# Kernel tuning notes

Hardware: AMD Instinct MI355X
Metric: run time of the kernel (lower is better)

The kernel has to match this reference:

```python
"""Two consecutive layers of a hybrid autoregressive decoder trunk.

Per layer (pre-RMSNorm, plain residual adds):
  h = RMSNorm(x)
  one combined input projection h @ W_in, columns partitioned into
    [conv B | conv C | conv u | FoX q | FoX k | FoX v | FoX forget logits |
     SWA q | SWA k | SWA v | merge-gate logits (3 x D_MODEL)]
  branch 0: short gated convolution  B * conv3_causal(C * u)          (512 channels)
  branch 1: forgetting attention, logits + sum_{s<j<=t} log f_j      (8 heads x 64)
  branch 2: sliding-window (128) GQA with per-head sinks and the shared
            T5 relative-position bias                                (8 q / 2 kv heads x 64)
  each branch -> D_MODEL via its own projection P_b; merged as
  sum_b sigmoid(gate_b) * P_b(branch_b); then one output projection W_o.
  x += W_o(merged)
  x += CrossAttn(RMSNorm(x), RMSNorm(mem))   (4 heads into 256 memory tokens)
  x += SwiGLU(RMSNorm(x))
Final RMSNorm.
Inputs: x (BATCH, SEQ, D_MODEL), mem (BATCH, 256, D_MODEL). Output: (BATCH, SEQ, D_MODEL).
"""
import math
import jax
import jax.numpy as jnp
from jax import lax

D_MODEL = 1024
BATCH = 4
SEQ = 8192
DEPTH = 2

HEAD_DIM = 64
BRANCH_WIDTH = D_MODEL // 2
N_BRANCH = 3
CONV_WIDTH = BRANCH_WIDTH
CONV_K = 3
FOX_HEADS = BRANCH_WIDTH // HEAD_DIM
SWA_HEADS = BRANCH_WIDTH // HEAD_DIM
SWA_KV_HEADS = 2
SWA_GROUP = SWA_HEADS // SWA_KV_HEADS
WINDOW = 128
BLOCK = 128
N_BUCKETS = 32
MAX_DISTANCE = WINDOW
MEM_LEN = 256
X_HEADS = 4
X_HEAD_DIM = D_MODEL // X_HEADS
_FF_RAW = -(-8 * D_MODEL // 3)
D_FF = -(-_FF_RAW // 256) * 256
IN_COLS = (3 * CONV_WIDTH + 3 * FOX_HEADS * HEAD_DIM + FOX_HEADS
           + (SWA_HEADS + 2 * SWA_KV_HEADS) * HEAD_DIM + N_BRANCH * D_MODEL)
RMS_EPS = 1e-6
NEG_INF = -1e30


def rms_norm(x, g):
    xf = x.astype(jnp.float32)
    y = xf * lax.rsqrt(jnp.mean(xf * xf, axis=-1, keepdims=True) + RMS_EPS)
    return (y * g.astype(jnp.float32)).astype(x.dtype)


def split_proj(proj):
    sizes = ([CONV_WIDTH] * 3 + [FOX_HEADS * HEAD_DIM] * 3 + [FOX_HEADS]
             + [SWA_HEADS * HEAD_DIM, SWA_KV_HEADS * HEAD_DIM, SWA_KV_HEADS * HEAD_DIM]
             + [N_BRANCH * D_MODEL])
    parts, off = [], 0
    for s in sizes:
        parts.append(proj[..., off:off + s])
        off += s
    return parts


def short_conv_branch(gate_b, gate_c, u, conv_w):
    z = gate_c * u
    y = lax.conv_general_dilated(
        z, conv_w[:, None, :].astype(z.dtype), window_strides=(1,),
        padding=[(CONV_K - 1, 0)], dimension_numbers=('NWC', 'WIO', 'NWC'),
        feature_group_count=CONV_WIDTH)
    return gate_b * y


def fox_branch(q, k, v, f_logit, f_bias):
    b, s = q.shape[0], q.shape[1]
    nb = s // BLOCK
    q = q.reshape(b, s, FOX_HEADS, HEAD_DIM)
    k = k.reshape(b, s, FOX_HEADS, HEAD_DIM)
    v = v.reshape(b, s, FOX_HEADS, HEAD_DIM)
    log_f = jax.nn.log_sigmoid(f_logit.astype(jnp.float32) + f_bias.astype(jnp.float32))
    c = jnp.cumsum(log_f, axis=1)
    c_k = c.transpose(0, 2, 1)
    q_blocks = q.reshape(b, nb, BLOCK, FOX_HEADS, HEAD_DIM).transpose(1, 0, 2, 3, 4)
    c_blocks = c.reshape(b, nb, BLOCK, FOX_HEADS).transpose(1, 0, 2, 3)
    starts = jnp.arange(nb, dtype=jnp.int32) * BLOCK
    k_pos = jnp.arange(s, dtype=jnp.int32)
    scale = HEAD_DIM ** -0.5

    def one_block(args):
        qi, ci, start = args
        logits = jnp.einsum('bqhd,bkhd->bhqk', qi, k).astype(jnp.float32) * scale
        logits = logits + ci.transpose(0, 2, 1)[..., None] - c_k[:, :, None, :]
        q_pos = start + jnp.arange(BLOCK, dtype=jnp.int32)
        causal = k_pos[None, :] <= q_pos[:, None]
        logits = jnp.where(causal[None, None], logits, NEG_INF)
        p = jax.nn.softmax(logits, axis=-1)
        return jnp.einsum('bhqk,bkhd->bqhd', p.astype(v.dtype), v)

    out = lax.map(one_block, (q_blocks, c_blocks, starts))
    return out.transpose(1, 0, 2, 3, 4).reshape(b, s, FOX_HEADS * HEAD_DIM)


def t5_bucket(n):
    n = jnp.maximum(n, 0)
    max_exact = N_BUCKETS // 2
    large = max_exact + (
        jnp.log(jnp.maximum(n, 1).astype(jnp.float32) / max_exact)
        / math.log(MAX_DISTANCE / max_exact) * (N_BUCKETS - max_exact)).astype(jnp.int32)
    large = jnp.minimum(large, N_BUCKETS - 1)
    return jnp.where(n < max_exact, n, large)


def swa_sink_branch(q, k, v, rel_bias, sink):
    b, s = q.shape[0], q.shape[1]
    nb = s // BLOCK
    qb = q.reshape(b, nb, BLOCK, SWA_KV_HEADS, SWA_GROUP, HEAD_DIM)
    kb = k.reshape(b, nb, BLOCK, SWA_KV_HEADS, HEAD_DIM)
    vb = v.reshape(b, nb, BLOCK, SWA_KV_HEADS, HEAD_DIM)

    def band(t):
        prev = jnp.concatenate([jnp.zeros_like(t[:, :1]), t[:, :-1]], axis=1)
        return jnp.concatenate([prev, t], axis=2)

    k_band, v_band = band(kb), band(vb)
    tq = jnp.arange(BLOCK, dtype=jnp.int32)
    sk = jnp.arange(2 * BLOCK, dtype=jnp.int32)
    dist = BLOCK + tq[:, None] - sk[None, :]
    in_window = (dist >= 0) & (dist < WINDOW)
    key_pos = jnp.arange(nb, dtype=jnp.int32)[:, None] * BLOCK - BLOCK + sk[None, :]
    mask = in_window[None] & (key_pos >= 0)[:, None, :]
    bias = rel_bias.astype(jnp.float32)[t5_bucket(dist)]
    bias = bias.reshape(BLOCK, 2 * BLOCK, SWA_KV_HEADS, SWA_GROUP).transpose(2, 3, 0, 1)
    logits = jnp.einsum('bnqkgd,bnskd->bnkgqs', qb, k_band).astype(jnp.float32) * HEAD_DIM ** -0.5
    logits = jnp.where(mask[None, :, None, None], logits + bias, NEG_INF)
    sink_l = sink.astype(jnp.float32).reshape(SWA_KV_HEADS, SWA_GROUP)[None, None, :, :, None]
    m = jnp.maximum(logits.max(axis=-1), sink_l)
    p = jnp.exp(logits - m[..., None])
    denom = p.sum(axis=-1) + jnp.exp(sink_l - m)
    p = p / denom[..., None]
    out = jnp.einsum('bnkgqs,bnskd->bnqkgd', p.astype(v.dtype), v_band)
    return out.reshape(b, s, SWA_HEADS * HEAD_DIM)


def cross_attention(xn, mem_n, w_q, w_kv, w_o):
    b, s = xn.shape[0], xn.shape[1]
    q = (xn @ w_q).reshape(b, s, X_HEADS, X_HEAD_DIM)
    kv = mem_n @ w_kv
    k = kv[..., :X_HEADS * X_HEAD_DIM].reshape(b, -1, X_HEADS, X_HEAD_DIM)
    v = kv[..., X_HEADS * X_HEAD_DIM:].reshape(b, -1, X_HEADS, X_HEAD_DIM)
    logits = jnp.einsum('bshd,bmhd->bhsm', q, k).astype(jnp.float32) * X_HEAD_DIM ** -0.5
    p = jax.nn.softmax(logits, axis=-1)
    o = jnp.einsum('bhsm,bmhd->bshd', p.astype(v.dtype), v).reshape(b, s, X_HEADS * X_HEAD_DIM)
    return o @ w_o


def swiglu(xn, w_gate, w_up, w_down):
    return (jax.nn.silu(xn @ w_gate) * (xn @ w_up)) @ w_down


def setup_inputs(seed: int = 0) -> dict:
    key = jax.random.key(seed)
    ks = jax.random.split(key, 22)
    f32 = jnp.float32

    def nrm(k, shape, scale):
        return scale * jax.random.normal(k, shape, f32)

    def gain(k, shape):
        return 1.0 + 0.1 * jax.random.normal(k, shape, f32)

    return {
        "x": nrm(ks[0], (BATCH, SEQ, D_MODEL), 1.0),
        "mem": nrm(ks[1], (BATCH, MEM_LEN, D_MODEL), 1.0),
        "mix_norm_g": gain(ks[2], (DEPTH, D_MODEL)),
        "w_in": nrm(ks[3], (DEPTH, D_MODEL, IN_COLS), D_MODEL ** -0.5),
        "forget_bias": 4.0 + 0.5 * jax.random.normal(ks[4], (DEPTH, FOX_HEADS), f32),
        "conv_w": nrm(ks[5], (DEPTH, CONV_K, CONV_WIDTH), CONV_K ** -0.5),
        "sink": nrm(ks[6], (DEPTH, SWA_HEADS), 0.5),
        "w_branch": nrm(ks[7], (DEPTH, N_BRANCH, BRANCH_WIDTH, D_MODEL), BRANCH_WIDTH ** -0.5),
        "w_mix_out": nrm(ks[8], (DEPTH, D_MODEL, D_MODEL), D_MODEL ** -0.5),
        "rel_bias": nrm(ks[9], (N_BUCKETS, SWA_HEADS), 0.5),
        "xattn_norm_g": gain(ks[10], (DEPTH, D_MODEL)),
        "mem_norm_g": gain(ks[11], (DEPTH, D_MODEL)),
        "w_xq": nrm(ks[12], (DEPTH, D_MODEL, X_HEADS * X_HEAD_DIM), D_MODEL ** -0.5),
        "w_xkv": nrm(ks[13], (DEPTH, D_MODEL, 2 * X_HEADS * X_HEAD_DIM), D_MODEL ** -0.5),
        "w_xo": nrm(ks[14], (DEPTH, X_HEADS * X_HEAD_DIM, D_MODEL), (X_HEADS * X_HEAD_DIM) ** -0.5),
        "ffn_norm_g": gain(ks[15], (DEPTH, D_MODEL)),
        "w_ffn_gate": nrm(ks[16], (DEPTH, D_MODEL, D_FF), D_MODEL ** -0.5),
        "w_ffn_up": nrm(ks[17], (DEPTH, D_MODEL, D_FF), D_MODEL ** -0.5),
        "w_ffn_down": nrm(ks[18], (DEPTH, D_FF, D_MODEL), D_FF ** -0.5),
        "final_norm_g": gain(ks[19], (D_MODEL,)),
    }


def reference(x, mem, mix_norm_g, w_in, forget_bias, conv_w, sink, w_branch, w_mix_out,
              rel_bias, xattn_norm_g, mem_norm_g, w_xq, w_xkv, w_xo, ffn_norm_g,
              w_ffn_gate, w_ffn_up, w_ffn_down, final_norm_g):
    b, s = x.shape[0], x.shape[1]
    for l in range(DEPTH):
        h = rms_norm(x, mix_norm_g[l])
        (c_b, c_c, c_u, f_q, f_k, f_v, f_g, s_q, s_k, s_v, gate_logits) = split_proj(h @ w_in[l])
        y_conv = short_conv_branch(c_b, c_c, c_u, conv_w[l])
        y_fox = fox_branch(f_q, f_k, f_v, f_g, forget_bias[l])
        y_swa = swa_sink_branch(s_q, s_k, s_v, rel_bias, sink[l])
        gates = jax.nn.sigmoid(gate_logits.reshape(b, s, N_BRANCH, D_MODEL))
        merged = (gates[:, :, 0] * (y_conv @ w_branch[l, 0])
                  + gates[:, :, 1] * (y_fox @ w_branch[l, 1])
                  + gates[:, :, 2] * (y_swa @ w_branch[l, 2]))
        x = x + merged @ w_mix_out[l]
        x = x + cross_attention(rms_norm(x, xattn_norm_g[l]), rms_norm(mem, mem_norm_g[l]),
                                w_xq[l], w_xkv[l], w_xo[l])
        x = x + swiglu(rms_norm(x, ffn_norm_g[l]), w_ffn_gate[l], w_ffn_up[l], w_ffn_down[l])
    return rms_norm(x, final_norm_g)
```

## Files before the change

### kernel.hip

```cpp
#include <hip/hip_runtime.h>
#include <hip/hip_cooperative_groups.h>
#include <cstdio>
#include <cstdint>
#include <hip/hip_bf16.h>
#include <cmath>
namespace cg = cooperative_groups;

#ifndef MK_DUP_LO
#define MK_DUP_LO -1
#define MK_DUP_HI -1
#define MK_DUPN 0
#endif
#ifndef MK_SINGLE
#define MK_SINGLE 1
#endif

#define LAS __attribute__((address_space(3)))
typedef unsigned short bf16_t;
typedef short bf16x8 __attribute__((ext_vector_type(8)));
typedef float f32x4 __attribute__((ext_vector_type(4)));
typedef unsigned u32x4 __attribute__((ext_vector_type(4)));
typedef unsigned u32x2 __attribute__((ext_vector_type(2)));
typedef short v4i16_t __attribute__((ext_vector_type(4)));

constexpr int DM = 1024, NB = 4, SEQ = 8192, TOK = NB * SEQ, DEPTH = 2;
constexpr int PROJ_LD = 6912, W1_ROWS = 7168, IN_COLS = 6920, DFF = 2816, MEMLEN = 256;
constexpr float LOG2E = 1.4426950408889634f;
constexpr float C2_64 = 0.125f * LOG2E;
constexpr float C2_256 = 0.0625f * LOG2E;
constexpr float RMS_EPS = 1e-6f;
constexpr int PC_B = 0, PC_C = 512, PC_U = 1024, PC_FQ = 1536, PC_FK = 2048, PC_FV = 2560, PC_SQ = 3072, PC_SK = 3584, PC_SV = 3712, PC_G = 3840;

constexpr size_t MiB = 1u << 20;
constexpr size_t WS_PART = 1 * MiB, WS_PARTM = 3 * MiB, WS_LOGF = 4 * MiB, WS_KX = 5 * MiB, WS_XB = 12 * MiB, WS_BIG = 76 * MiB;
constexpr size_t DO_W = 0, W_LAYER = 40 * MiB, DO_WKVT = 80 * MiB, DO_KVM = 88 * MiB, DO_MEMB = 96 * MiB;
constexpr size_t WO_W1T = 0, WO_WBT = 14 * MiB, WO_WOT = 17 * MiB, WO_WXQT = 19 * MiB, WO_WXOT = 21 * MiB, WO_WGUT = 23 * MiB, WO_WDT = 34 * MiB;
constexpr size_t BIG_MIN = (size_t)TOK * (DM + DFF) * 2;
constexpr size_t WS_MERGED2 = WS_BIG + BIG_MIN;
constexpr size_t WS_NEED2 = WS_MERGED2 + (size_t)TOK * DM * 2, WS_NEED1 = WS_BIG + (size_t)TOK * PROJ_LD * 2;

constexpr int LDS_BYTES = 147456;

__device__ __forceinline__ unsigned cvt_pk_bf16(float lo, float hi) { unsigned r; asm("v_cvt_pk_bf16_f32 %0, %1, %2" : "=v"(r) : "v"(lo), "v"(hi)); return r; }
__device__ __forceinline__ float bf_lo(unsigned w) { return __uint_as_float(w << 16); }
__device__ __forceinline__ float bf_hi(unsigned w) { return __uint_as_float(w & 0xffff0000u); }
__device__ __forceinline__ float fast_sigmoid(float v) { return __builtin_amdgcn_rcpf(1.0f + __builtin_amdgcn_exp2f(-v * LOG2E)); }

namespace pg8 {
constexpr int BM = 256, BK = 64, HALF = 128, HTB = HALF * BK * 2, STAGE_BYTES = 8 * HTB, NXCD = 8, WGM = 8;
__host__ __device__ __forceinline__ int lds_byte(int r, int c) { const int st = (r >> 4) * 2 + (c >> 5), rr = r & 15, cc = c & 31, ob = rr * 64 + cc * 2; return st * 1024 + (ob ^ (((ob >> 9) & 1) << 5)); }
__host__ __device__ __forceinline__ void stage_rc(int b, int& R, int& C) { const int st = b / 1024, sb = b % 1024, swz = sb ^ (((sb >> 9) & 1) << 5); R = (st >> 1) * 16 + swz / 64; C = (st & 1) * 32 + (swz % 64) / 2; }
__host__ __device__ __forceinline__ int perm32(int rho) { const int n = rho >> 4, i = rho & 15; return 8 * (i >> 2) + 4 * n + (i & 3); }

struct Unit { int pm, pn, seg, idx; };
struct Gemm { const bf16_t* A; const bf16_t* Bt; int lda, ldb, K, sas, sbs;
    __device__ __forceinline__ int sa(int s) const { return s * sas; } __device__ __forceinline__ int sb(int s) const { return s * sbs; } };

template <int NSEG> struct StaticOrder {
    int nM, nN, nwg, G, c;
    __device__ void init(int M, int N, int G_, int c_) { nM = M / BM; nN = N / BM; nwg = nM * nN; G = G_; c = c_; }
    __device__ bool next(int i, Unit& u) const {
        const int ui = i / NSEG; u.seg = i - ui * NSEG; u.idx = ui;
        const long L = (long)ui * G + c; if (L >= nwg) return false;
        int wgid = (int)L; { const int q = nwg / NXCD, r = nwg % NXCD, xcd = wgid % NXCD, off = wgid / NXCD; wgid = (xcd < r ? xcd * (q + 1) : r * (q + 1) + (xcd - r) * q) + off; }
        const int nig = WGM * nN, gid = wgid / nig, fm = gid * WGM, gsz = (nM - fm) < WGM ? (nM - fm) : WGM;
        u.pm = fm + ((wgid % nig) % gsz); u.pn = (wgid % nig) / gsz; return true;
    }
};

template <class Epi, int NSEG>
__device__ __forceinline__ void gemm_phase(LAS unsigned char* lds, const Gemm g, const StaticOrder<NSEG>& S, const Epi& E) {
    int tid_ = threadIdx.x; asm volatile("" : "+v"(tid_));
    const int tid = tid_, wid = __builtin_amdgcn_readfirstlane(tid >> 6), lane = tid & 63, wr = wid >> 2, wc = wid & 3, fr = lane & 15, fq = lane >> 4;
    const int K = g.K, nt = K / BK;
    unsigned voffA[2], voffB[2];
#pragma unroll
    for (int i = 0; i < 2; ++i) { int R, C; stage_rc(tid * 16 + i * 8192, R, C); const int Rb = (R & ~31) + perm32(R & 31);
        voffA[i] = (unsigned)(R * g.lda + C) * 2u; voffB[i] = (unsigned)(Rb * g.ldb + C) * 2u; }
// ... 6 lines not shown
#define PG8_SB(b, h) ((4 + (b) * 2 + (h)) * HTB)
#define PG8_STAGE(bufoff, gbase, voff) do { _Pragma("unroll") for (int _i = 0; _i < 2; ++_i) \
        __builtin_amdgcn_global_load_lds((const unsigned*)((const char*)(gbase) + (voff)[_i]), (LAS unsigned*)(lds + (bufoff) + ldsw + _i * 8192), 16, 0, 0); } while (0)
#define PG8_LDA(dst, b, h) do { _Pragma("unroll") for (int m = 0; m < 4; ++m) _Pragma("unroll") for (int k = 0; k < 2; ++k) dst[m][k] = *(const LAS bf16x8*)(lds + PG8_SA(b, h) + aoff + m * 2048 + k * 1024); } while (0)
#define PG8_LDB(dst, b, h) do { _Pragma("unroll") for (int n = 0; n < 2; ++n) _Pragma("unroll") for (int k = 0; k < 2; ++k) dst[n][k] = *(const LAS bf16x8*)(lds + PG8_SB(b, h) + boff + n * 2048 + k * 1024); } while (0)
#define PG8_MMA(ai, bj, At, Bt) do { __builtin_amdgcn_s_setprio(1); _Pragma("unroll") for (int m = 0; m < 4; ++m) _Pragma("unroll") for (int n = 0; n < 2; ++n) _Pragma("unroll") for (int k = 0; k < 2; ++k) \
        acc[ai][bj][m][n] = __builtin_amdgcn_mfma_f32_16x16x32_bf16(Bt[n][k], At[m][k], acc[ai][bj][m][n], 0, 0, 0); __builtin_amdgcn_s_setprio(0); } while (0)
#define PG8_WAIT_V(n) asm volatile("s_waitcnt vmcnt(" #n ")" ::: "memory")
#define PG8_WAIT_L(n) asm volatile("s_waitcnt lgkmcnt(" #n ")" ::: "memory")
#define PG8_BAR __builtin_amdgcn_s_barrier()
#define PG8_SCHED __builtin_amdgcn_sched_barrier(0)
    Unit cur, nxt; int ui = 0;
    if (!S.next(0, cur)) return;
    f32x4 acc[2][2][4][2];
#pragma unroll
    for (int a = 0; a < 2; ++a)
#pragma unroll
        for (int b = 0; b < 2; ++b)
#pragma unroll
            for (int m = 0; m < 4; ++m)
#pragma unroll
                for (int n = 0; n < 2; ++n) acc[a][b][m][n] = (f32x4){0.f, 0.f, 0.f, 0.f};
    bf16x8 At[4][2], B0[2][2], B1[2][2];
    const char* cA = (const char*)g.A + (size_t)cur.pm * tstepA + (size_t)g.sa(cur.seg) * 2; const char* cB = (const char*)g.Bt + (size_t)cur.pn * tstepB + (size_t)g.sb(cur.seg) * 2;
    PG8_STAGE(PG8_SB(0, 0), cB, voffB); PG8_STAGE(PG8_SB(0, 1), cB + hstepB, voffB); PG8_STAGE(PG8_SA(0, 0), cA, voffA); PG8_STAGE(PG8_SA(0, 1), cA + hstepA, voffA);
    if (wr == 1) PG8_BAR;
    PG8_WAIT_V(2); PG8_BAR;
    PG8_STAGE(PG8_SB(1, 0), cB + kstep, voffB); PG8_STAGE(PG8_SA(1, 0), cA + kstep, voffA); PG8_STAGE(PG8_SB(1, 1), cB + hstepB + kstep, voffB);
    PG8_WAIT_V(6); PG8_BAR;
    for (;;) {
        const bool has_next = S.next(ui + 1, nxt);
        const char* nA = has_next ? (const char*)g.A + (size_t)nxt.pm * tstepA + (size_t)g.sa(nxt.seg) * 2 : cA;
        const char* nB = has_next ? (const char*)g.Bt + (size_t)nxt.pn * tstepB + (size_t)g.sb(nxt.seg) * 2 : cB;
        for (int t = 0; t < nt; t += 2) {
            const bool last = (t == nt - 2);
            const char* a1 = cA + (size_t)(t + 1) * kstep;
            const char* a2 = last ? nA : cA + (size_t)(t + 2) * kstep; const char* b2 = last ? nB : cB + (size_t)(t + 2) * kstep;
            const char* a3 = a2 + kstep; const char* b3 = b2 + kstep;
            PG8_LDB(B0, 0, 0); PG8_LDB(B1, 0, 1); PG8_SCHED; PG8_LDA(At, 0, 0); PG8_STAGE(PG8_SA(1, 1), a1 + hstepA, voffA);
            PG8_WAIT_V(8); PG8_WAIT_L(0); PG8_BAR; PG8_MMA(0, 0, At, B0); PG8_MMA(0, 1, At, B1); PG8_BAR; PG8_SCHED;
            PG8_LDA(At, 0, 1); PG8_STAGE(PG8_SB(0, 0), b2, voffB); PG8_STAGE(PG8_SB(0, 1), b2 + hstepB, voffB); PG8_STAGE(PG8_SA(0, 0), a2, voffA);
            PG8_WAIT_V(8); PG8_WAIT_L(0); PG8_BAR; PG8_MMA(1, 0, At, B0); PG8_MMA(1, 1, At, B1); PG8_BAR; PG8_SCHED;
            PG8_LDB(B0, 1, 0); PG8_LDB(B1, 1, 1); PG8_SCHED; PG8_LDA(At, 1, 0); PG8_STAGE(PG8_SA(0, 1), a2 + hstepA, voffA);
            PG8_WAIT_V(8); PG8_WAIT_L(0); PG8_BAR; PG8_MMA(0, 0, At, B0); PG8_MMA(0, 1, At, B1); PG8_BAR; PG8_SCHED;
            PG8_LDA(At, 1, 1); PG8_STAGE(PG8_SB(1, 0), b3, voffB); PG8_STAGE(PG8_SB(1, 1), b3 + hstepB, voffB); PG8_STAGE(PG8_SA(1, 0), a3, voffA);
            PG8_WAIT_V(8); PG8_WAIT_L(0); PG8_BAR; PG8_MMA(1, 0, At, B0); PG8_MMA(1, 1, At, B1); PG8_BAR; PG8_SCHED;
        }
        if (wr == 0) PG8_BAR;
        E(acc, cur, wr, wc, fr, fq);
        if (!has_next) break;
        if (NSEG == 1 || cur.seg == NSEG - 1) {
#pragma unroll
            for (int a = 0; a < 2; ++a)
#pragma unroll
                for (int b = 0; b < 2; ++b)
#pragma unroll
// ... 171 lines not shown
#pragma unroll
                for (int bj = 0; bj < 2; ++bj) *(u32x4*)(rowp + bj * 128) = pack8(acc[ai][bj][m][0] * r, acc[ai][bj][m][1] * r);
            }
    }
};
struct EpiSwiglu {
    bf16_t* H; const LAS float* tab;
    __device__ __forceinline__ void operator()(Acc& acc, const pg8::Unit& u, int wr, int wc, int fr, int fq) const {
        const int row0 = u.pm * 256 + wr * 64 + fr, col0 = u.pn * 128 + wc * 32 + 8 * fq;
        float rs[2][4]; row_rstd(tab, u, wr, fr, rs);
#pragma unroll
        for (int ai = 0; ai < 2; ++ai)
#pragma unroll
            for (int m = 0; m < 4; ++m) {
                const float r = rs[ai][m];
                f32x4 h0, h1;
#pragma unroll
                for (int j = 0; j < 4; ++j) {
                    const float g0 = acc[ai][0][m][0][j] * r, u0 = acc[ai][1][m][0][j] * r, g1 = acc[ai][0][m][1][j] * r, u1 = acc[ai][1][m][1][j] * r;
                    h0[j] = g0 * fast_sigmoid(g0) * u0; h1[j] = g1 * fast_sigmoid(g1) * u1;
                }
                *(u32x4*)(H + (size_t)(row0 + ai * 128 + m * 16) * DFF + col0) = pack8(h0, h1);
            }
    }
};

__device__ const unsigned char T5_BUCKET[128] = {0, 1, 2, 3, 4, 5, 6, 7, 8, 9, 10, 11, 12, 13, 14, 15, 16, 16, 16, 17, 17, 18, 18, 18, 19, 19, 19, 20, 20, 20, 20, 21, 21, 21, 21, 22, 22, 22, 22, 22, 23, 23, 23, 23, 23, 23, 24, 24, 24, 24, 24, 24, 25, 25, 25, 25, 25, 25, 25, 26, 26, 26, 26, 26, 26, 26, 26, 27, 27, 27, 27, 27, 27, 27, 27, 27, 27, 28, 28, 28, 28, 28, 28, 28, 28, 28, 28, 29, 29, 29, 29, 29, 29, 29, 29, 29, 29, 29, 29, 30, 30, 30, 30, 30, 30, 30, 30, 30, 30, 30, 30, 30, 30, 31, 31, 31, 31, 31, 31, 31, 31, 31, 31, 31, 31, 31, 31, 31};

__device__ __forceinline__ v4i16_t vtr(const LAS unsigned char* p) { return __builtin_amdgcn_ds_read_tr16_b64_v4i16((LAS v4i16_t*)p); }

template <int HD, int NQ, int MODE, int STG>
__device__ __forceinline__ void attn_unit(LAS unsigned char* lds, const bf16_t* Qp, int ldq, const bf16_t* Kp, int ldk, const bf16_t* Vp, int ldv, bf16_t* Op, int ldo,
                                          int q0, int t_lo, int t_hi, int bt_head, float sink2) {
    constexpr int KS = HD * 2 + 16, VS = HD * 2 + 32, NKS = HD / 32, NDB = HD / 16, CH = HD / 64, CPR = HD / 8;
    constexpr int TILE_B = 64 * KS + 64 * VS, OFF_BT = STG * TILE_B;
    int tid_ = threadIdx.x; asm volatile("" : "+v"(tid_));
    const int tid = tid_, lane = tid & 63, wid = __builtin_amdgcn_readfirstlane(tid >> 6), ql = lane & 15, kq = lane >> 4;
    const int qw = 16 * NQ * wid, qabs = q0 + qw;
    bf16x8 qf[NQ][NKS];
#pragma unroll
    for (int qb = 0; qb < NQ; ++qb)
#pragma unroll
        for (int ks = 0; ks < NKS; ++ks) qf[qb][ks] = *(const bf16x8*)(Qp + (size_t)(qw + 16 * qb + ql) * ldq + 32 * ks + 8 * kq);
    f32x4 o[NQ][NDB]; float mrun[NQ], lrun[NQ];
#pragma unroll
    for (int qb = 0; qb < NQ; ++qb) { mrun[qb] = (MODE == 1) ? sink2 : -1e30f; lrun[qb] = 0.f;
// ... 513 lines not shown
#if MK_DUP_HI == 12
#define PH_END_12() PH_END_DUP()
#else
#define PH_END_12() PH_END_PLAIN()
#endif
    volatile LAS unsigned* MISC = (volatile LAS unsigned*)(lds + 146432);
    if (tid < 32) MISC[tid] = 0u;
    __syncthreads();
    XcdBarrier bar; bar.bar = (unsigned*)ws; bar.x = 0; bar.st = nullptr;
    if (hi - lo > 1) bar = xcd_barrier_post((unsigned*)ws, MISC + 8);

    PH_BEGIN(0)
        LAS float* scr = (LAS float*)(lds + wave * 16640);
        for (int l = 0; l < DEPTH; ++l) {
            unsigned char* wl = dsc + DO_W + (size_t)l * W_LAYER;
            bf16_t* W1T = (bf16_t*)(wl + WO_W1T);
            const float* w_in = args.in[3] + (size_t)l * DM * IN_COLS; const float* mixg = args.in[2] + l * DM;
            tr_job(w_in, IN_COLS, DM, 0, 3072, 3072, mixg, W1T, DM, 0, 0, scr, lane, gw, NGW);
            tr_job(w_in, IN_COLS, DM, 3080, 3840, 3840, mixg, W1T, DM, 3072, 0, scr, lane, gw, NGW);
            tr_job(w_in, IN_COLS, DM, 3072, 64, 8, mixg, W1T, DM, 6912, 0, scr, lane, gw, NGW);
            for (int i = gw * 64 + lane; i < 192 * DM / 8; i += NGW * 64) *(u32x4*)(W1T + (size_t)6976 * DM + (size_t)i * 8) = (u32x4){0u, 0u, 0u, 0u};
            for (int b = 0; b < 3; ++b) tr_job(args.in[7] + ((size_t)l * 3 + b) * 512 * DM, DM, 512, 0, DM, DM, nullptr, (bf16_t*)(wl + WO_WBT), 1536, 0, 512 * b, scr, lane, gw, NGW);
            tr_job(args.in[8] + (size_t)l * DM * DM, DM, DM, 0, DM, DM, nullptr, (bf16_t*)(wl + WO_WOT), DM, 0, 0, scr, lane, gw, NGW);
            tr_job(args.in[12] + (size_t)l * DM * DM, DM, DM, 0, DM, DM, args.in[10] + l * DM, (bf16_t*)(wl + WO_WXQT), DM, 0, 0, scr, lane, gw, NGW);
            tr_job(args.in[13] + (size_t)l * DM * 2048, 2048, DM, 0, 2048, 2048, args.in[11] + l * DM, WKVT, DM, 2048 * l, 0, scr, lane, gw, NGW);
            tr_job(args.in[14] + (size_t)l * DM * DM, DM, DM, 0, DM, DM, nullptr, (bf16_t*)(wl + WO_WXOT), DM, 0, 0, scr, lane, gw, NGW);
            {
                const float* wg = args.in[16] + (size_t)l * DM * DFF; const float* wu = args.in[17] + (size_t)l * DM * DFF; const float* fg = args.in[15] + l * DM;
                bf16_t* WGUT = (bf16_t*)(wl + WO_WGUT);
                for (int it = gw; it < 16 * 88; it += NGW) { const int kb = it / 88, d = it % 88, j = d >> 2, s = (d >> 1) & 1, i = d & 1;
                    tr_item(s ? wu : wg, DFF, 128 * j + 64 * i, 64, fg, WGUT, DM, 64 * d, 0, 64 * kb, scr, lane); }
            }
            tr_job(args.in[18] + (size_t)l * DFF * DM, DM, DFF, 0, DM, DM, nullptr, (bf16_t*)(wl + WO_WDT), DFF, 0, 0, scr, lane, gw, NGW);
        }
        for (int m = gw; m < TOK; m += 4 * NGW) rows_to_bf16<4>(x_in, Xb, part, m, NGW, lane);
        for (int m = gw; m < NB * MEMLEN; m += NGW) rows_to_bf16<1>(mem_in, memb, partM, m, 0, lane);
    }
    PH_END(0);
    for (int l = 0; l < DEPTH; ++l) {
        unsigned char* wl = dsc + DO_W + (size_t)l * W_LAYER;
        for (int ch = 0; ch < NCH; ++ch) {
            const int r0 = ch * TC;
            bf16_t* proj = BIG;
            PH_BEGIN(2)
                pg8::Gemm g{Xb + (size_t)r0 * DM, (const bf16_t*)(wl + WO_W1T), DM, DM, DM, 0, 0}; pg8::StaticOrder<1> S; S.init(TC, W1_ROWS, G, bx);
                prep_rstd(lds, part + (size_t)r0 * 16, S);
                EpiInProj E{proj, logf, (const LAS float*)(lds + RSTD_TAB_OFF), args.in[4] + l * 8};
                pg8::gemm_phase<EpiInProj, 1>(lds, g, S, E);
            }
            PH_END(2);
            PH_BEGIN(3)
                if (l == 0 && ch == 0 && G >= 128 && bx >= G - 64) {
                    pg8::Gemm g{memb, WKVT, DM, DM, DM, 0, 0}; pg8::StaticOrder<1> S; S.init(NB * MEMLEN, 4096, 64, bx - (G - 64));
                    prep_rstd(lds, partM, S);
                    EpiScale E{KVm, 4096, (const LAS float*)(lds + RSTD_TAB_OFF), 1.0f};
                    pg8::gemm_phase<EpiScale, 1>(lds, g, S, E);
                    __syncthreads();
                }
                for (int sb = bx; sb < BPC * 8; sb += G) {
                    const int bl = sb >> 3, h = sb & 7;
                    const float* lf = logf + (size_t)(bl * SEQ + 16 * tid) * 8 + h;
                    float v[16]; float run = 0.f;
#pragma unroll
                    for (int i = 0; i < 16; ++i) { run += lf[i * 8]; v[i] = run; }
                    float xs = run;
#pragma unroll
                    for (int d = 1; d < 64; d <<= 1) { const float y = __shfl_up(xs, d); if (lane >= d) xs += y; }
                    LAS float* wsum = (LAS float*)lds;
                    __syncthreads();
                    if (lane == 63) wsum[wave] = xs;
                    __syncthreads();
                    float off = xs - run;
                    for (int w = 0; w < wave; ++w) off += wsum[w];
                    u32x4* co = (u32x4*)(ws + WS_KX) + (size_t)sb * SEQ + 16 * tid;
#pragma unroll
                    for (int i = 0; i < 16; ++i) {
                        const float nv = -(off + v[i]) * LOG2E;
                        const unsigned a = cvt_pk_bf16(nv, 0.f) & 0xffffu; const float r1 = nv - __uint_as_float(a << 16);
                        const unsigned b = cvt_pk_bf16(r1, 0.f) & 0xffffu; const float r2 = r1 - __uint_as_float(b << 16);
                        const unsigned c = cvt_pk_bf16(r2, 0.f) & 0xffffu;
                        co[i] = (u32x4){a | (b << 16), c | 0x3f800000u, 0x3f803f80u, 0u};
                    }
                    __syncthreads();
                }
                {
                    const float* cw = args.in[5] + (size_t)l * 3 * 512;
                    const int nsb = (G > 2 * BPC * 8) ? BPC * 8 : 0;
                    for (int item = (bx - nsb) * 512 + tid; bx >= nsb && item < (TC / 8) * 64; item += (G - nsb) * 512) {
                        const int cgp = item & 63, t0 = (item >> 6) * 8, c0 = cgp * 8;
                        float w0[8], w1[8], w2[8], z1[8], z2[8];
#pragma unroll
                        for (int j = 0; j < 8; ++j) { w0[j] = cw[c0 + j]; w1[j] = cw[512 + c0 + j]; w2[j] = cw[1024 + c0 + j]; z1[j] = 0.f; z2[j] = 0.f; }
                        if ((t0 % SEQ) != 0) {
                            const bf16_t* p2 = proj + (size_t)(t0 - 2) * PROJ_LD + c0; const bf16_t* p1 = proj + (size_t)(t0 - 1) * PROJ_LD + c0;
                            const u32x4 c2 = *(const u32x4*)(p2 + PC_C), u2 = *(const u32x4*)(p2 + PC_U), c1 = *(const u32x4*)(p1 + PC_C), u1 = *(const u32x4*)(p1 + PC_U);
#pragma unroll
                            for (int j = 0; j < 4; ++j) { z2[2 * j] = bf_lo(c2[j]) * bf_lo(u2[j]); z2[2 * j + 1] = bf_hi(c2[j]) * bf_hi(u2[j]); z1[2 * j] = bf_lo(c1[j]) * bf_lo(u1[j]); z1[2 * j + 1] = bf_hi(c1[j]) * bf_hi(u1[j]); }
                        }
                        u32x4 yo[8];
#pragma unroll
                        for (int i = 0; i < 8; ++i) {
                            bf16_t* p = proj + (size_t)(t0 + i) * PROJ_LD + c0;
                            const u32x4 cc = *(const u32x4*)(p + PC_C), uu = *(const u32x4*)(p + PC_U), bb = *(const u32x4*)(p + PC_B);
                            float z0[8], y[8];
#pragma unroll
                            for (int j = 0; j < 4; ++j) { z0[2 * j] = bf_lo(cc[j]) * bf_lo(uu[j]); z0[2 * j + 1] = bf_hi(cc[j]) * bf_hi(uu[j]); }
#pragma unroll
                            for (int j = 0; j < 4; ++j) { y[2 * j] = bf_lo(bb[j]) * (w0[2 * j] * z2[2 * j] + w1[2 * j] * z1[2 * j] + w2[2 * j] * z0[2 * j]);
                                y[2 * j + 1] = bf_hi(bb[j]) * (w0[2 * j + 1] * z2[2 * j + 1] + w1[2 * j + 1] * z1[2 * j + 1] + w2[2 * j + 1] * z0[2 * j + 1]); }
                            u32x4 o; o.x = cvt_pk_bf16(y[0], y[1]); o.y = cvt_pk_bf16(y[2], y[3]); o.z = cvt_pk_bf16(y[4], y[5]); o.w = cvt_pk_bf16(y[6], y[7]);
                            yo[i] = o;
// ... 25 lines not shown
                            const int row0 = rb * 16, bh = (row0 / SEQ) * 8 + hd, qb = (row0 % SEQ) >> 8;
                            const unsigned db = __float_as_uint(md), dkey = (db & 0x80000000u) ? ~db : (db | 0x80000000u);
                            atomicMax(tq + bh, __float_as_uint(mq)); atomicMax(tq + 32 + bh, __float_as_uint(mk)); atomicMax(tq + 64 + bh * 32 + qb, dkey);
                        }
                    }
                }
                __syncthreads();
                {
                    LAS float* bt8 = (LAS float*)(lds + 6 * (64 * 144 + 64 * 160));
                    int t3 = threadIdx.x; asm volatile("" : "+v"(t3));
                    for (int idx = t3; idx < 1024; idx += 512) bt8[idx] = args.in[9][(int)T5_BUCKET[idx & 127] * 8 + (idx >> 7)] * LOG2E;
                }
                __syncthreads();
                for (int un = vcu; un < BPC * 8 * 32; un += G) {
                    const int qb = un & 31, hq = (un >> 5) & 7, bl = un >> 8, kvh = hq >> 2;
                    const bf16_t* base = proj + (size_t)bl * SEQ * PROJ_LD;
                    const int q0 = qb * 256; const int tl = q0 >= 128 ? (q0 - 128) / 64 : 0;
                    attn_unit<64, 2, 1, 6>(lds, base + (size_t)q0 * PROJ_LD + PC_SQ + hq * 64, PROJ_LD, base + PC_SK + kvh * 64, PROJ_LD, base + PC_SV + kvh * 64, PROJ_LD,
                                        proj + ((size_t)bl * SEQ + q0) * PROJ_LD + PC_SQ + hq * 64, PROJ_LD, q0, tl, (q0 + 256) / 64, hq, args.in[6][l * 8 + hq] * LOG2E);
                }
            }
            PH_END(3);
            PH_BEGIN(4)
                const int inst = l * NCH + ch, nbh = BPC * 8, nun = nbh * 32;
                unsigned* qctr = (unsigned*)(ws + 20480) + 64 * inst;
                const unsigned* tq = (const unsigned*)(ws + 32768) + inst * 1088;
                volatile LAS int* sh = (volatile LAS int*)(lds + 146944);
                for (;;) {
                    __syncthreads();
                    if (wave == 0) {
                        int u = 0; if (lane == 0) u = (int)atomicAdd(qctr, 1u);
                        u = __builtin_amdgcn_readfirstlane(u);
                        int t0 = 0;
                        if (u < nun) {
                            const int qb = 31 - u / nbh, bh = u % nbh, NT = 4 * qb + 4;
                            const u32x4* kx = (const u32x4*)(ws + WS_KX) + (size_t)bh * SEQ;
                            const float qk = sqrtf(__uint_as_float(tq[bh]) * __uint_as_float(tq[32 + bh])) * 1.0001f;
                            const unsigned dkey = tq[64 + bh * 32 + qb]; const float dmin = -__uint_as_float((dkey & 0x80000000u) ? (dkey & 0x7fffffffu) : ~dkey);
                            const u32x4 w0 = kx[qb * 256]; const float nk0 = bf_lo(w0.x) + bf_hi(w0.x) + bf_lo(w0.y);
                            const bool valid = (2 * lane + 2 <= NT - 4);
                            float nkp = 0.f; if (valid) { const u32x4 w = kx[128 * lane + 127]; nkp = bf_lo(w.x) + bf_hi(w.x) + bf_lo(w.y); }
                            const bool skip = valid && (nkp - nk0 + qk - dmin <= -32.0f);
                            const unsigned long long mk = __ballot(skip);
                            const int np = (~mk == 0ull) ? 64 : (__ffsll((long long)~mk) - 1);
                            t0 = 2 * np;
                        }
                        if (lane == 0) { sh[0] = u; sh[1] = t0; }
                    }
                    __syncthreads();
                    const int u = sh[0], t0 = sh[1];
                    if (u >= nun) break;
                    const int qb = 31 - u / nbh, bh = u % nbh;
                    fox::attn_unit<32>(bh >> 3, bh & 7, qb, (const fox::bf16*)(proj + PC_FQ), (const fox::bf16*)(proj + PC_FK), (const fox::bf16*)(proj + PC_FV),
                                      (const fox::bf16*)(ws + WS_KX) + (size_t)bh * SEQ * 8, (fox::bf16*)(proj + PC_FQ), (char*)lds_raw, t0);
                }
            }
            PH_END(4);
            PH_BEGIN(5)
                pg8::Gemm g{proj, (const bf16_t*)(wl + WO_WBT), PROJ_LD, 1536, 512, 1536, 512}; pg8::StaticOrder<3> S; S.init(TC, DM, G, bx);
                EpiMerge E{proj, NCH == 1 ? proj + PC_G : (bf16_t*)(ws + WS_MERGED2) + (size_t)r0 * DM, NCH == 1 ? PROJ_LD : DM};
                pg8::gemm_phase<EpiMerge, 3>(lds, g, S, E);
            }
            PH_END(5);
        }
        PH_BEGIN(6)
            pg8::Gemm g{NCH == 1 ? BIG + PC_G : (const bf16_t*)(ws + WS_MERGED2), (const bf16_t*)(wl + WO_WOT), NCH == 1 ? PROJ_LD : DM, DM, DM, 0, 0}; pg8::StaticOrder<1> S; S.init(TOK, DM, G, bx);
            EpiResid E{l == 0 ? x_in : nullptr, Xb, part};
            pg8::gemm_phase<EpiResid, 1>(lds, g, S, E);
        }
        PH_END(6);
        bf16_t* Qx = BIG;
        PH_BEGIN(7)
            pg8::Gemm g{Xb, (const bf16_t*)(wl + WO_WXQT), DM, DM, DM, 0, 0}; pg8::StaticOrder<1> S; S.init(TOK, DM, G, bx);
            prep_rstd(lds, part, S);
            EpiScale E{Qx, DM, (const LAS float*)(lds + RSTD_TAB_OFF), C2_256};
            pg8::gemm_phase<EpiScale, 1>(lds, g, S, E);
        }
        PH_END(7);
        PH_BEGIN(8)
            for (int un = vcu; un < NB * 4 * 64; un += G) {
                const int qb = un & 63, h = (un >> 6) & 3, b = un >> 8;
                const bf16_t* kv = KVm + (size_t)b * MEMLEN * 4096 + l * 2048 + h * 256;
                bf16_t* q = Qx + ((size_t)b * SEQ + qb * 128) * DM + h * 256;
                attn_unit<256, 1, 2, 1>(lds, q, DM, kv, 4096, kv + 1024, 4096, q, DM, 0, 0, 4, 0, 0.f);
            }
        }
        PH_END(8);
        PH_BEGIN(9)
            pg8::Gemm g{Qx, (const bf16_t*)(wl + WO_WXOT), DM, DM, DM, 0, 0}; pg8::StaticOrder<1> S; S.init(TOK, DM, G, bx);
            EpiResid E{nullptr, Xb, part};
            pg8::gemm_phase<EpiResid, 1>(lds, g, S, E);
        }
        PH_END(9);
        bf16_t* Hb = BIG;
        PH_BEGIN(10)
            pg8::Gemm g{Xb, (const bf16_t*)(wl + WO_WGUT), DM, DM, DM, 0, 0}; pg8::StaticOrder<1> S; S.init(TOK, 2 * DFF, G, bx);
            prep_rstd(lds, part, S);
            EpiSwiglu E{Hb, (const LAS float*)(lds + RSTD_TAB_OFF)};
            pg8::gemm_phase<EpiSwiglu, 1>(lds, g, S, E);
        }
        PH_END(10);
        PH_BEGIN(11)
            pg8::Gemm g{Hb, (const bf16_t*)(wl + WO_WDT), DFF, DFF, DFF, 0, 0}; pg8::StaticOrder<1> S; S.init(TOK, DM, G, bx);
            EpiResid E{nullptr, Xb, part};
            pg8::gemm_phase<EpiResid, 1>(lds, g, S, E);
        }
        PH_END(11);
    }
    PH_BEGIN(12)
        const float* fg = args.in[19];
        int t2 = threadIdx.x; asm volatile("" : "+v"(t2));
        const int lane = t2 & 63, gw = vcu * 8 + (t2 >> 6);
// ... 11 lines not shown
                const float rstd = 1.0f / sqrtf(wave_sum(s) * (1.0f / DM) + RMS_EPS);
#pragma unroll
                for (int j = 0; j < 4; ++j) { const f32x4 gg = *((const f32x4*)fg + lane + 64 * j); orow[64 * j] = v[j] * rstd * gg; }
            }
        }
    }
    PH_END(12);
#undef PH_ON
#undef PH_END
#undef PH_BEGIN
}

extern "C" void kernel_launch(void* const* d_in, const int* in_sizes, int n_in, void* d_out, int out_size, void* d_ws, size_t ws_size, hipStream_t stream) {
    static int grid = 0;
    if (grid == 0) {
        int dev = 0, cus = 0;
        if (n_in != 20 || out_size != TOK * DM || ws_size < WS_NEED2) { fprintf(stderr, "kernel_launch: unexpected problem (n_in %d out %d ws %zu)\n", n_in, out_size, ws_size); grid = -1; return; }
        hipGetDevice(&dev); hipDeviceGetAttribute(&cus, hipDeviceAttributeMultiprocessorCount, dev);
        if (hipFuncSetAttribute((const void*)mk_fwd, hipFuncAttributeMaxDynamicSharedMemorySize, LDS_BYTES) != hipSuccess) { fprintf(stderr, "kernel_launch: hipFuncSetAttribute failed\n"); grid = -1; return; }
        int per_cu = 0;
        hipOccupancyMaxActiveBlocksPerMultiprocessor(&per_cu, (const void*)mk_fwd, 512, LDS_BYTES);
        (void)hipGetLastError();
        fprintf(stderr, "kernel_launch: cus %d per_cu %d ws %zu\n", cus, per_cu, ws_size);
        grid = cus;
    }
    if (grid < 0) return;
    if (hipMemsetAsync(d_ws, 0, 32768, stream) != hipSuccess) { fprintf(stderr, "kernel_launch: memset failed\n"); return; }
    Args a{};
    for (int i = 0; i < 20; ++i) a.in[i] = (const float*)d_in[i];
    a.out = (float*)d_out; a.ws = (unsigned char*)d_ws; a.nch = (ws_size >= WS_NEED1) ? 1 : 2; a.pad = 0;
    const int nph = 1 + DEPTH * (a.nch * 4 + 6) + 1;
#if MK_SINGLE
    a.ph_lo = 0; a.ph_hi = nph;
    void* kargs[] = {&a};
    hipError_t e = hipLaunchCooperativeKernel((const void*)mk_fwd, dim3(grid), dim3(512), kargs, LDS_BYTES, stream);
    if (e != hipSuccess) fprintf(stderr, "cooperative launch failed: %s\n", hipGetErrorString(e));
#else
    for (int p = 0; p < nph; ++p) { a.ph_lo = p; a.ph_hi = p + 1; hipLaunchKernelGGL(mk_fwd, dim3(grid), dim3(512), LDS_BYTES, stream, a); }
#endif
}
```

Measured before the change: 3.704 ms.

## Fold cross-attention memory K/V into per-batch weights and drop the attention phase

Cross-attention over the fixed memory is rewritten algebraically. Per batch and head, Wq·K^T (with the RMSNorm gain and softmax scale folded in) and V·Wo are precomputed into per-batch fused matrices. The query GEMM now produces the logits directly, and a softmax epilogue writes the probabilities. The output GEMM multiplies them by the folded V·Wo with a per-batch B offset. This removes the separate flash-attention phase and the Q/O weight GEMMs, at the cost of an extra precompute GEMM in phase 4, more workspace, and a hard requirement of 256 CUs.

```diff
diff --git a/kernel.hip b/kernel.hip
--- a/kernel.hip
+++ b/kernel.hip
@@ -34,6 +34,7 @@
 constexpr size_t MiB = 1u << 20;
 constexpr size_t WS_PART = 1 * MiB, WS_PARTM = 3 * MiB, WS_LOGF = 4 * MiB, WS_KX = 5 * MiB, WS_XB = 12 * MiB, WS_BIG = 76 * MiB;
 constexpr size_t DO_W = 0, W_LAYER = 40 * MiB, DO_WKVT = 80 * MiB, DO_KVM = 88 * MiB, DO_MEMB = 96 * MiB;
+constexpr size_t DO_QKF0 = 98 * MiB, DO_VWF0 = 106 * MiB, DO_QKF1 = 114 * MiB, DO_VWF1 = DO_WKVT;
 constexpr size_t WO_W1T = 0, WO_WBT = 14 * MiB, WO_WOT = 17 * MiB, WO_WXQT = 19 * MiB, WO_WXOT = 21 * MiB, WO_WGUT = 23 * MiB, WO_WDT = 34 * MiB;
 constexpr size_t BIG_MIN = (size_t)TOK * (DM + DFF) * 2;
 constexpr size_t WS_MERGED2 = WS_BIG + BIG_MIN;
@@ -53,7 +54,9 @@
 __host__ __device__ __forceinline__ int perm32(int rho) { const int n = rho >> 4, i = rho & 15; return 8 * (i >> 2) + 4 * n + (i & 3); }
 
 struct Unit { int pm, pn, seg, idx; };
-struct Gemm { const bf16_t* A; const bf16_t* Bt; int lda, ldb, K, sas, sbs;
+struct Gemm { const bf16_t* A; const bf16_t* Bt; int lda, ldb, K, sas, sbs; int bsB = 0, ppb = 1;
+    __device__ __forceinline__ size_t sbat(int pm) const { return bsB ? (size_t)(pm / ppb) * (size_t)bsB * 2 : (size_t)0; }
+
     __device__ __forceinline__ int sa(int s) const { return s * sas; } __device__ __forceinline__ int sb(int s) const { return s * sbs; } };
 
 template <int NSEG> struct StaticOrder {
@@ -106,7 +109,7 @@
 #pragma unroll
                 for (int n = 0; n < 2; ++n) acc[a][b][m][n] = (f32x4){0.f, 0.f, 0.f, 0.f};
     bf16x8 At[4][2], B0[2][2], B1[2][2];
-    const char* cA = (const char*)g.A + (size_t)cur.pm * tstepA + (size_t)g.sa(cur.seg) * 2; const char* cB = (const char*)g.Bt + (size_t)cur.pn * tstepB + (size_t)g.sb(cur.seg) * 2;
+    const char* cA = (const char*)g.A + (size_t)cur.pm * tstepA + (size_t)g.sa(cur.seg) * 2; const char* cB = (const char*)g.Bt + g.sbat(cur.pm) + (size_t)cur.pn * tstepB + (size_t)g.sb(cur.seg) * 2;
     PG8_STAGE(PG8_SB(0, 0), cB, voffB); PG8_STAGE(PG8_SB(0, 1), cB + hstepB, voffB); PG8_STAGE(PG8_SA(0, 0), cA, voffA); PG8_STAGE(PG8_SA(0, 1), cA + hstepA, voffA);
     if (wr == 1) PG8_BAR;
     PG8_WAIT_V(2); PG8_BAR;
@@ -115,7 +118,7 @@
     for (;;) {
         const bool has_next = S.next(ui + 1, nxt);
         const char* nA = has_next ? (const char*)g.A + (size_t)nxt.pm * tstepA + (size_t)g.sa(nxt.seg) * 2 : cA;
-        const char* nB = has_next ? (const char*)g.Bt + (size_t)nxt.pn * tstepB + (size_t)g.sb(nxt.seg) * 2 : cB;
+        const char* nB = has_next ? (const char*)g.Bt + g.sbat(nxt.pm) + (size_t)nxt.pn * tstepB + (size_t)g.sb(nxt.seg) * 2 : cB;
         for (int t = 0; t < nt; t += 2) {
             const bool last = (t == nt - 2);
             const char* a1 = cA + (size_t)(t + 1) * kstep;
@@ -333,6 +336,73 @@
                 }
                 *(u32x4*)(H + (size_t)(row0 + ai * 128 + m * 16) * DFF + col0) = pack8(h0, h1);
             }
+    }
+};
+
+struct EpiFold {
+    bf16_t* O; int pms, pns, off; float sc;
+    __device__ __forceinline__ void operator()(Acc& acc, const pg8::Unit& u, int wr, int wc, int fr, int fq) const {
+        int fr_ = fr, fq_ = fq; asm volatile("" : "+v"(fr_), "+v"(fq_));
+        bf16_t* base = O + (size_t)u.pm * pms + (size_t)u.pn * pns + off + (size_t)(wr * 64 + fr_) * 1024 + wc * 32 + 8 * fq_;
+#pragma unroll
+        for (int ai = 0; ai < 2; ++ai)
+#pragma unroll
+            for (int m = 0; m < 4; ++m)
+#pragma unroll
+                for (int bj = 0; bj < 2; ++bj) *(u32x4*)(base + (size_t)(ai * 128 + m * 16) * 1024 + bj * 128) = pack8(acc[ai][bj][m][0] * sc, acc[ai][bj][m][1] * sc);
+    }
+};
+struct EpiSoftmax {
+    bf16_t* P; const LAS float* tab; LAS float* ex;
+    __device__ __forceinline__ void operator()(Acc& acc, const pg8::Unit& u, int wr, int wc, int fr, int fq) const {
+        { int a_ = fr, b_ = fq; asm volatile("" : "+v"(a_), "+v"(b_)); fr = a_; fq = b_; }
+        float rs[2][4]; row_rstd(tab, u, wr, fr, rs);
+#pragma unroll
+        for (int ai = 0; ai < 2; ++ai)
+#pragma unroll
+            for (int m = 0; m < 4; ++m) {
+                float mx = -INFINITY;
+#pragma unroll
+                for (int bj = 0; bj < 2; ++bj)
+#pragma unroll
+                    for (int n = 0; n < 2; ++n) { acc[ai][bj][m][n] *= rs[ai][m]; const f32x4 v = acc[ai][bj][m][n]; mx = fmaxf(mx, fmaxf(fmaxf(v[0], v[1]), fmaxf(v[2], v[3]))); }
+                mx = fmaxf(mx, __shfl_xor(mx, 16)); mx = fmaxf(mx, __shfl_xor(mx, 32));
+                if (fq == 0) ex[(ai * 128 + wr * 64 + m * 16 + fr) * 4 + wc] = mx;
+            }
+        asm volatile("s_waitcnt lgkmcnt(0)" ::: "memory"); __builtin_amdgcn_s_barrier(); asm volatile("" ::: "memory");
+        float rmx[2][4];
+#pragma unroll
+        for (int ai = 0; ai < 2; ++ai)
+#pragma unroll
+            for (int m = 0; m < 4; ++m) { const f32x4 e = *(const LAS f32x4*)(ex + (ai * 128 + wr * 64 + m * 16 + fr) * 4); rmx[ai][m] = fmaxf(fmaxf(e[0], e[1]), fmaxf(e[2], e[3])); }
+        asm volatile("s_waitcnt lgkmcnt(0)" ::: "memory"); __builtin_amdgcn_s_barrier(); asm volatile("" ::: "memory");
+#pragma unroll
+        for (int ai = 0; ai < 2; ++ai)
+#pragma unroll
+            for (int m = 0; m < 4; ++m) {
+                float sm = 0.f;
+#pragma unroll
+                for (int bj = 0; bj < 2; ++bj)
+#pragma unroll
+                    for (int n = 0; n < 2; ++n)
+#pragma unroll
+                        for (int j = 0; j < 4; ++j) { const float p = __builtin_amdgcn_exp2f(acc[ai][bj][m][n][j] - rmx[ai][m]); acc[ai][bj][m][n][j] = p; sm += p; }
+                sm += __shfl_xor(sm, 16); sm += __shfl_xor(sm, 32);
+                if (fq == 0) ex[(ai * 128 + wr * 64 + m * 16 + fr) * 4 + wc] = sm;
+            }
+        asm volatile("s_waitcnt lgkmcnt(0)" ::: "memory"); __builtin_amdgcn_s_barrier(); asm volatile("" ::: "memory");
+        int fr_ = fr, fq_ = fq; asm volatile("" : "+v"(fr_), "+v"(fq_));
+        const int row0 = u.pm * 256 + wr * 64 + fr_, col0 = u.pn * 256 + wc * 32 + 8 * fq_;
+#pragma unroll
+        for (int ai = 0; ai < 2; ++ai)
+#pragma unroll
+            for (int m = 0; m < 4; ++m) {
+                const f32x4 e = *(const LAS f32x4*)(ex + (ai * 128 + wr * 64 + m * 16 + fr) * 4);
+                const float inv = 1.0f / ((e[0] + e[1]) + (e[2] + e[3]));
+#pragma unroll
+                for (int bj = 0; bj < 2; ++bj) *(u32x4*)(P + (size_t)(row0 + ai * 128 + m * 16) * DM + col0 + bj * 128) = pack8(acc[ai][bj][m][0] * inv, acc[ai][bj][m][1] * inv);
+            }
+        asm volatile("s_waitcnt lgkmcnt(0)" ::: "memory"); __builtin_amdgcn_s_barrier(); asm volatile("" ::: "memory");
     }
 };
 
@@ -892,7 +962,10 @@
             for (int i = gw * 64 + lane; i < 192 * DM / 8; i += NGW * 64) *(u32x4*)(W1T + (size_t)6976 * DM + (size_t)i * 8) = (u32x4){0u, 0u, 0u, 0u};
             for (int b = 0; b < 3; ++b) tr_job(args.in[7] + ((size_t)l * 3 + b) * 512 * DM, DM, 512, 0, DM, DM, nullptr, (bf16_t*)(wl + WO_WBT), 1536, 0, 512 * b, scr, lane, gw, NGW);
             tr_job(args.in[8] + (size_t)l * DM * DM, DM, DM, 0, DM, DM, nullptr, (bf16_t*)(wl + WO_WOT), DM, 0, 0, scr, lane, gw, NGW);
-            tr_job(args.in[12] + (size_t)l * DM * DM, DM, DM, 0, DM, DM, args.in[10] + l * DM, (bf16_t*)(wl + WO_WXQT), DM, 0, 0, scr, lane, gw, NGW);
+            {
+                const float* wq = args.in[12] + (size_t)l * DM * DM; const float* gq = args.in[10] + l * DM; bf16_t* WQ2 = (bf16_t*)(wl + WO_WXQT);
+                for (int i = gw * 64 + lane; i < DM * DM / 8; i += NGW * 64) { const int k = i >> 7; const float gg = gq[k]; const f32x4 a = *(const f32x4*)(wq + (size_t)i * 8) * gg, b = *(const f32x4*)(wq + (size_t)i * 8 + 4) * gg; *(u32x4*)(WQ2 + (size_t)i * 8) = pack8(a, b); }
+            }
             tr_job(args.in[13] + (size_t)l * DM * 2048, 2048, DM, 0, 2048, 2048, args.in[11] + l * DM, WKVT, DM, 2048 * l, 0, scr, lane, gw, NGW);
             tr_job(args.in[14] + (size_t)l * DM * DM, DM, DM, 0, DM, DM, nullptr, (bf16_t*)(wl + WO_WXOT), DM, 0, 0, scr, lane, gw, NGW);
             {
@@ -920,6 +993,8 @@
             }
             PH_END(2);
             PH_BEGIN(3)
+                int tidp = threadIdx.x; asm volatile("" : "+v"(tidp));
+                const int lanep = tidp & 63, wavep = __builtin_amdgcn_readfirstlane(tidp >> 6);
                 if (l == 0 && ch == 0 && G >= 128 && bx >= G - 64) {
                     pg8::Gemm g{memb, WKVT, DM, DM, DM, 0, 0}; pg8::StaticOrder<1> S; S.init(NB * MEMLEN, 4096, 64, bx - (G - 64));
                     prep_rstd(lds, partM, S);
@@ -929,20 +1004,20 @@
                 }
                 for (int sb = bx; sb < BPC * 8; sb += G) {
                     const int bl = sb >> 3, h = sb & 7;
-                    const float* lf = logf + (size_t)(bl * SEQ + 16 * tid) * 8 + h;
+                    const float* lf = logf + (size_t)(bl * SEQ + 16 * tidp) * 8 + h;
                     float v[16]; float run = 0.f;
 #pragma unroll
                     for (int i = 0; i < 16; ++i) { run += lf[i * 8]; v[i] = run; }
                     float xs = run;
 #pragma unroll
-                    for (int d = 1; d < 64; d <<= 1) { const float y = __shfl_up(xs, d); if (lane >= d) xs += y; }
+                    for (int d = 1; d < 64; d <<= 1) { const float y = __shfl_up(xs, d); if (lanep >= d) xs += y; }
                     LAS float* wsum = (LAS float*)lds;
                     __syncthreads();
-                    if (lane == 63) wsum[wave] = xs;
+                    if (lanep == 63) wsum[wavep] = xs;
                     __syncthreads();
                     float off = xs - run;
-                    for (int w = 0; w < wave; ++w) off += wsum[w];
-                    u32x4* co = (u32x4*)(ws + WS_KX) + (size_t)sb * SEQ + 16 * tid;
+                    for (int w = 0; w < wavep; ++w) off += wsum[w];
+                    u32x4* co = (u32x4*)(ws + WS_KX) + (size_t)sb * SEQ + 16 * tidp;
 #pragma unroll
                     for (int i = 0; i < 16; ++i) {
                         const float nv = -(off + v[i]) * LOG2E;
@@ -956,7 +1031,7 @@
                 {
                     const float* cw = args.in[5] + (size_t)l * 3 * 512;
                     const int nsb = (G > 2 * BPC * 8) ? BPC * 8 : 0;
-                    for (int item = (bx - nsb) * 512 + tid; bx >= nsb && item < (TC / 8) * 64; item += (G - nsb) * 512) {
+                    for (int item = (bx - nsb) * 512 + tidp; bx >= nsb && item < (TC / 8) * 64; item += (G - nsb) * 512) {
                         const int cgp = item & 63, t0 = (item >> 6) * 8, c0 = cgp * 8;
                         float w0[8], w1[8], w2[8], z1[8], z2[8];
 #pragma unroll
@@ -1028,13 +1103,35 @@
             }
             PH_END(3);
             PH_BEGIN(4)
+                int tidq = threadIdx.x; asm volatile("" : "+v"(tidq));
+                const int waveq = __builtin_amdgcn_readfirstlane(tidq >> 6);
+                if (l == 0 && ch == 0) {
+                    {   int ci = bx >> 4; asm volatile("" : "+s"(ci));
+                        const int fl = ci >> 3, ty = (ci >> 2) & 1, fh = ci & 3;
+                        unsigned char* wlf = dsc + DO_W + (size_t)fl * W_LAYER;
+                        const bf16_t* kvl = KVm + fl * 2048 + fh * 256;
+                        pg8::StaticOrder<1> S; S.init(NB * MEMLEN, DM, 16, bx & 15);
+                        bf16_t* fo = (bf16_t*)(dsc + (ty == 0 ? (fl == 0 ? DO_QKF0 : DO_QKF1) : (fl == 0 ? DO_VWF0 : DO_VWF1)));
+                        if (ty == 0) {
+                            pg8::Gemm g{kvl, (const bf16_t*)(wlf + WO_WXQT) + fh * 256, 4096, DM, 256, 0, 0};
+                            EpiFold E{fo, DM * DM, 256, fh * 256 * DM, C2_256};
+                            pg8::gemm_phase<EpiFold, 1>(lds, g, S, E);
+                        } else {
+                            pg8::Gemm g{(const bf16_t*)(wlf + WO_WXOT) + fh * 256, kvl + 1024, DM, 4096, 256, 0, 0};
+                            EpiFold E{fo, 256 * DM, DM * DM, fh * 256, 1.0f};
+                            pg8::gemm_phase<EpiFold, 1>(lds, g, S, E);
+                        }
+                        __syncthreads();
+                    }
+                }
                 const int inst = l * NCH + ch, nbh = BPC * 8, nun = nbh * 32;
                 unsigned* qctr = (unsigned*)(ws + 20480) + 64 * inst;
                 const unsigned* tq = (const unsigned*)(ws + 32768) + inst * 1088;
                 volatile LAS int* sh = (volatile LAS int*)(lds + 146944);
                 for (;;) {
                     __syncthreads();
-                    if (wave == 0) {
+                    if (waveq == 0) {
+                        int lane = threadIdx.x & 63; asm volatile("" : "+v"(lane));
                         int u = 0; if (lane == 0) u = (int)atomicAdd(qctr, 1u);
                         u = __builtin_amdgcn_readfirstlane(u);
                         int t0 = 0;
@@ -1076,24 +1173,16 @@
         }
         PH_END(6);
         bf16_t* Qx = BIG;
+        const bf16_t* QKF = (const bf16_t*)(dsc + (l == 0 ? DO_QKF0 : DO_QKF1)); const bf16_t* VWF = (const bf16_t*)(dsc + (l == 0 ? DO_VWF0 : DO_VWF1));
         PH_BEGIN(7)
-            pg8::Gemm g{Xb, (const bf16_t*)(wl + WO_WXQT), DM, DM, DM, 0, 0}; pg8::StaticOrder<1> S; S.init(TOK, DM, G, bx);
+            pg8::Gemm g{Xb, QKF, DM, DM, DM, 0, 0}; g.bsB = DM * DM; g.ppb = SEQ / 256; pg8::StaticOrder<1> S; S.init(TOK, DM, G, bx);
             prep_rstd(lds, part, S);
-            EpiScale E{Qx, DM, (const LAS float*)(lds + RSTD_TAB_OFF), C2_256};
-            pg8::gemm_phase<EpiScale, 1>(lds, g, S, E);
+            EpiSoftmax E{Qx, (const LAS float*)(lds + RSTD_TAB_OFF), (LAS float*)(lds + RSTD_TAB_OFF + 4096)};
+            pg8::gemm_phase<EpiSoftmax, 1>(lds, g, S, E);
         }
         PH_END(7);
-        PH_BEGIN(8)
-            for (int un = vcu; un < NB * 4 * 64; un += G) {
-                const int qb = un & 63, h = (un >> 6) & 3, b = un >> 8;
-                const bf16_t* kv = KVm + (size_t)b * MEMLEN * 4096 + l * 2048 + h * 256;
-                bf16_t* q = Qx + ((size_t)b * SEQ + qb * 128) * DM + h * 256;
-                attn_unit<256, 1, 2, 1>(lds, q, DM, kv, 4096, kv + 1024, 4096, q, DM, 0, 0, 4, 0, 0.f);
-            }
-        }
-        PH_END(8);
         PH_BEGIN(9)
-            pg8::Gemm g{Qx, (const bf16_t*)(wl + WO_WXOT), DM, DM, DM, 0, 0}; pg8::StaticOrder<1> S; S.init(TOK, DM, G, bx);
+            pg8::Gemm g{Qx, VWF, DM, DM, DM, 0, 0}; g.bsB = DM * DM; g.ppb = SEQ / 256; pg8::StaticOrder<1> S; S.init(TOK, DM, G, bx);
             EpiResid E{nullptr, Xb, part};
             pg8::gemm_phase<EpiResid, 1>(lds, g, S, E);
         }
@@ -1151,6 +1240,7 @@
         hipOccupancyMaxActiveBlocksPerMultiprocessor(&per_cu, (const void*)mk_fwd, 512, LDS_BYTES);
         (void)hipGetLastError();
         fprintf(stderr, "kernel_launch: cus %d per_cu %d ws %zu\n", cus, per_cu, ws_size);
+        if (cus != 256) { fprintf(stderr, "kernel_launch: built for a 256-CU device (got %d)\n", cus); grid = -1; return; }
         grid = cus;
     }
     if (grid < 0) return;
@@ -1158,7 +1248,7 @@
     Args a{};
     for (int i = 0; i < 20; ++i) a.in[i] = (const float*)d_in[i];
     a.out = (float*)d_out; a.ws = (unsigned char*)d_ws; a.nch = (ws_size >= WS_NEED1) ? 1 : 2; a.pad = 0;
-    const int nph = 1 + DEPTH * (a.nch * 4 + 6) + 1;
+    const int nph = 1 + DEPTH * (a.nch * 4 + 5) + 1;
 #if MK_SINGLE
     a.ph_lo = 0; a.ph_hi = nph;
     void* kargs[] = {&a};
```

Result: faster. 3.513 ms (-5.1%).
